# Kernel optimization log

Measured on AMD Instinct MI355X. Metric: run time of the kernel, lower is better.

## Reference

```python
"""Hybrid streaming-encoder trunk with parallel head groups (Hymba-style).

Each of DEPTH layers:
  h   = RMSNorm(x)
  u   = h @ W_in                       # one combined input projection, columns partitioned among groups
  A   = Conformer conv group on u[:, :, conv cols]   (GLU -> causal depthwise conv(31) -> LayerNorm -> swish)
  B   = RetNet retention group on u[:, :, ret cols]  (rotary q/k, chunk-causal multi-scale decay retention
        in chunkwise-recurrent form, per-head RMSNorm, swish output gate)
  x   = x + concat([A, B]) @ W_out     # one output projection
  x   = x + relu(RMSNorm(x) @ W1)^2 @ W2
Final RMSNorm.

Inputs:  x (BATCH, SEQ, D_MODEL) float32 plus per-layer weights stacked on a leading DEPTH axis.
Output:  (BATCH, SEQ, D_MODEL).
Chunk-causality: frames are grouped in chunks of CHUNK; retention lets a frame read its whole chunk
(decay gamma^|i-j| inside the chunk) and all earlier chunks (decay gamma^(n-m)); the depthwise
convolution is left-padded so frame t reads t-30..t only.
"""
import jax, jax.numpy as jnp
from jax import lax

D_MODEL = 1024
BATCH = 2
SEQ = 8192
DEPTH = 2

CHUNK = 64
MIX_WIDTH = D_MODEL
CONV_WIDTH = MIX_WIDTH // 2
RET_WIDTH = MIX_WIDTH - CONV_WIDTH
RET_HEADS = 4
RET_HEAD_DIM = RET_WIDTH // RET_HEADS
CONV_KERNEL = 31
D_FF = 4 * D_MODEL
ROPE_BASE = 10000.0
EPS = 1e-6
IN_WIDTH = 2 * CONV_WIDTH + 4 * RET_WIDTH


def rms_norm(x, g):
    xf = x.astype(jnp.float32)
    y = xf * lax.rsqrt(jnp.mean(xf * xf, axis=-1, keepdims=True) + EPS)
    return (y * g.astype(jnp.float32)).astype(x.dtype)


def layer_norm(x, g, b):
    xf = x.astype(jnp.float32)
    mu = jnp.mean(xf, axis=-1, keepdims=True)
    var = jnp.mean(jnp.square(xf - mu), axis=-1, keepdims=True)
    y = (xf - mu) * lax.rsqrt(var + EPS)
    return (y * g.astype(jnp.float32) + b.astype(jnp.float32)).astype(x.dtype)


def conv_group(u, w_dw, b_dw, ln_g, ln_b):
    a, gate = jnp.split(u, 2, axis=-1)
    h = a * jax.nn.sigmoid(gate)
    h = lax.conv_general_dilated(
        h, w_dw[:, None, :], window_strides=(1,),
        padding=[(CONV_KERNEL - 1, 0)],
        dimension_numbers=("NWC", "WIO", "NWC"),
        feature_group_count=CONV_WIDTH) + b_dw
    h = layer_norm(h, ln_g, ln_b)
    return jax.nn.silu(h)


def rotary(x, cos, sin):
    x1, x2 = jnp.split(x, 2, axis=-1)
    c = cos[None, :, None, :]
    s = sin[None, :, None, :]
    return jnp.concatenate([x1 * c - x2 * s, x1 * s + x2 * c], axis=-1)


def chunk_retention(q, k, v):
    b, s, h, d = q.shape
    n = s // CHUNK
    dt = q.dtype
    q = q.reshape(b, n, CHUNK, h, d)
    k = k.reshape(b, n, CHUNK, h, d)
    v = v.reshape(b, n, CHUNK, h, d)
    log_gamma = jnp.log(1.0 - jnp.exp2(-5.0 - jnp.arange(h, dtype=jnp.float32)))
    idx = jnp.arange(CHUNK, dtype=jnp.float32)
    dist = jnp.abs(idx[:, None] - idx[None, :])
    d_intra = jnp.exp(log_gamma[:, None, None] * dist[None]).astype(dt)
    w_key = jnp.exp(log_gamma[:, None] * (CHUNK - 1 - idx)[None]).astype(dt)
    w_qry = jnp.exp(log_gamma[:, None] * (idx + 1.0)[None]).astype(dt)
    g_chunk = jnp.exp(log_gamma * CHUNK).astype(dt)[None, :, None, None]

    scores = jnp.einsum("bnihd,bnjhd->bnhij", q, k) * d_intra
    o_intra = jnp.einsum("bnhij,bnjhe->bnihe", scores, v)

    kv = jnp.einsum("bnjhd,hj,bnjhe->nbhde", k, w_key, v)

    def step(state, kv_c):
        return state * g_chunk + kv_c, state

    _, s_prev = lax.scan(step, jnp.zeros((b, h, d, d), dt), kv)
    o_inter = jnp.einsum("bnihd,hi,nbhde->bnihe", q, w_qry, s_prev)
    return (o_intra + o_inter).reshape(b, s, h, d)


def retention_group(q, k, v, g, norm_g, cos, sin):
    b, s, _ = q.shape
    q = rotary(q.reshape(b, s, RET_HEADS, RET_HEAD_DIM), cos, sin)
    k = rotary(k.reshape(b, s, RET_HEADS, RET_HEAD_DIM), cos, sin) * (RET_HEAD_DIM ** -0.5)
    v = v.reshape(b, s, RET_HEADS, RET_HEAD_DIM)
    o = chunk_retention(q, k, v)
    o = rms_norm(o, norm_g.reshape(RET_HEADS, RET_HEAD_DIM))
    return o.reshape(b, s, RET_WIDTH) * jax.nn.silu(g)


def setup_inputs(seed: int = 0) -> dict:
    key = jax.random.key(seed)
    ks = jax.random.split(key, 16)
    f32 = jnp.float32
    nrm = lambda k, shape, scale: jax.random.normal(k, shape, f32) * scale
    return {
        "x": nrm(ks[0], (BATCH, SEQ, D_MODEL), 1.0),
        "norm1_g": 1.0 + nrm(ks[1], (DEPTH, D_MODEL), 0.02),
        "w_in": nrm(ks[2], (DEPTH, D_MODEL, IN_WIDTH), D_MODEL ** -0.5),
        "conv_w": nrm(ks[3], (DEPTH, CONV_KERNEL, CONV_WIDTH), CONV_KERNEL ** -0.5),
        "conv_b": nrm(ks[4], (DEPTH, CONV_WIDTH), 0.02),
        "conv_ln_g": 1.0 + nrm(ks[5], (DEPTH, CONV_WIDTH), 0.02),
        "conv_ln_b": nrm(ks[6], (DEPTH, CONV_WIDTH), 0.02),
        "ret_norm_g": 1.0 + nrm(ks[7], (DEPTH, RET_WIDTH), 0.02),
        "w_out": nrm(ks[8], (DEPTH, MIX_WIDTH, D_MODEL), MIX_WIDTH ** -0.5),
        "norm2_g": 1.0 + nrm(ks[9], (DEPTH, D_MODEL), 0.02),
        "w_ff1": nrm(ks[10], (DEPTH, D_MODEL, D_FF), D_MODEL ** -0.5),
        "w_ff2": nrm(ks[11], (DEPTH, D_FF, D_MODEL), D_FF ** -0.5),
        "final_g": 1.0 + nrm(ks[12], (D_MODEL,), 0.02),
    }


def reference(x, norm1_g, w_in, conv_w, conv_b, conv_ln_g, conv_ln_b, ret_norm_g,
              w_out, norm2_g, w_ff1, w_ff2, final_g):
    s = x.shape[1]
    pos = jnp.arange(s, dtype=jnp.float32)
    inv_freq = ROPE_BASE ** (-jnp.arange(0, RET_HEAD_DIM, 2, dtype=jnp.float32) / RET_HEAD_DIM)
    ang = pos[:, None] * inv_freq[None, :]
    cos = jnp.cos(ang).astype(x.dtype)
    sin = jnp.sin(ang).astype(x.dtype)
    split_at = [2 * CONV_WIDTH + i * RET_WIDTH for i in range(4)]

    for l in range(DEPTH):
        h = rms_norm(x, norm1_g[l])
        u = h @ w_in[l]
        u_conv, q, k, v, g = jnp.split(u, split_at, axis=-1)
        a_out = conv_group(u_conv, conv_w[l], conv_b[l], conv_ln_g[l], conv_ln_b[l])
        b_out = retention_group(q, k, v, g, ret_norm_g[l], cos, sin)
        x = x + jnp.concatenate([a_out, b_out], axis=-1) @ w_out[l]
        h = rms_norm(x, norm2_g[l])
        x = x + jnp.square(jax.nn.relu(h @ w_ff1[l])) @ w_ff2[l]
    return rms_norm(x, final_g)
```

## Files before the change

kernel.hip:

```cpp
#include <hip/hip_runtime.h>
#include <hip/hip_cooperative_groups.h>
#include <cstdio>
#include <cstdint>
namespace cg = cooperative_groups;
namespace pg8 {
#define PG8_LAS __attribute__((address_space(3)))
typedef unsigned short bf16_t;
typedef short bf16x8 __attribute__((ext_vector_type(8)));
typedef float f32x4 __attribute__((ext_vector_type(4)));
typedef unsigned u32x4 __attribute__((ext_vector_type(4)));
constexpr int BM = 256, BK = 64, HALF = 128, HTB = HALF * BK * 2  , STAGE_BYTES = 8 * HTB, NXCD = 8, WGM = 8;

__host__ __device__ __forceinline__ int lds_byte(int r, int c) { const int st = (r >> 4) * 2 + (c >> 5), rr = r & 15, cc = c & 31, ob = rr * 64 + cc * 2; return st * 1024 + (ob ^ (((ob >> 9) & 1) << 5)); }
__host__ __device__ __forceinline__ void stage_rc(int b, int& R, int& C) { const int st = b / 1024, sb = b % 1024, swz = sb ^ (((sb >> 9) & 1) << 5); R = (st >> 1) * 16 + swz / 64; C = (st & 1) * 32 + (swz % 64) / 2; }
__host__ __device__ __forceinline__ int perm32(int rho) { const int n = rho >> 4, i = rho & 15; return 8 * (i >> 2) + 4 * n + (i & 3); }

struct Unit { int pm, pn; };
struct Gemm { const bf16_t* A; const bf16_t* Bt; int M, N, K; };

struct StaticOrder {
    int nM, nN, nwg, G, c;
    __host__ __device__ void init(int M, int N, int G_, int c_) { nM = M / BM; nN = N / BM; nwg = nM * nN; G = G_; c = c_; }
    __host__ __device__ bool next(int i, Unit& u) const {
        const long L = (long)i * G + c; if (L >= nwg) return false;
// ... 238 lines not shown
#pragma unroll
        for (int j = 0; j < 4; ++j) { v[j] = xr[64 * j]; s += (v[j].x * v[j].x + v[j].y * v[j].y) + (v[j].z * v[j].z + v[j].w * v[j].w); }
        s = wave_sum(s);
        u32x2* o8 = (u32x2*)(xb + (size_t)m * DM) + lane;
#pragma unroll
        for (int j = 0; j < 4; ++j) { u32x2 w; w.x = pk2(v[j].x, v[j].y); w.y = pk2(v[j].z, v[j].w); o8[64 * j] = w; }
        if (lane == 0) ssq[m] = s;
    }
    const int gt = blockIdx.x * NT + tid, NGT = gridDim.x * NT;
    for (int i = gt; i < 4 * M; i += NGT) ssq[M + i] = 0.f;
    f32x2* cs = (f32x2*)(a.ws + WS_CS);
    for (int i = gt; i < SEQ * 64; i += NGT) { const int pos = i >> 6, f = i & 63;
        const float invf = (float)exp2(-(double)f * (13.287712379549449 / 64.0));
        const float ang = (float)pos * invf;
        double rev = (double)ang * 0.15915494309189535; rev -= floor(rev);
        const float fr = (float)rev;
        cs[i] = (f32x2){__builtin_amdgcn_cosf(fr), __builtin_amdgcn_sinf(fr)}; }
}

__device__ __forceinline__ void conv_tile(const Args& a, int l, int tile, LAS unsigned char* lds, int tid, int lane, int wave) {
    LAS float* H = (LAS float*)lds;
    const bf16* u = (const bf16*)(a.ws + WS_U); bf16* mix = (bf16*)(a.ws + WS_MIX);
    const int b = tile >> 8, t0 = (tile & 255) * 32; const size_t rowbase = (size_t)b * SEQ;
    for (int e = tid; e < 62 * 64; e += NT) {
        const int r = e >> 6, ch = (e & 63) * 8, t = t0 - 30 + r;
        f32x4 h0 = {0.f, 0.f, 0.f, 0.f}, h1 = {0.f, 0.f, 0.f, 0.f};
        if (t >= 0) { const bf16* p = u + (rowbase + t) * INW + ch; const u32x4 av = *(const u32x4*)p, gv = *(const u32x4*)(p + CW);
            h0[0] = bflo(av.x) * fast_sigmoid(bflo(gv.x)); h0[1] = bfhi(av.x) * fast_sigmoid(bfhi(gv.x)); h0[2] = bflo(av.y) * fast_sigmoid(bflo(gv.y)); h0[3] = bfhi(av.y) * fast_sigmoid(bfhi(gv.y));
            h1[0] = bflo(av.z) * fast_sigmoid(bflo(gv.z)); h1[1] = bfhi(av.z) * fast_sigmoid(bfhi(gv.z)); h1[2] = bflo(av.w) * fast_sigmoid(bflo(gv.w)); h1[3] = bfhi(av.w) * fast_sigmoid(bfhi(gv.w)); }
        *(LAS f32x4*)(H + r * 512 + ch) = h0; *(LAS f32x4*)(H + r * 512 + ch + 4) = h1;
    }
    __syncthreads();
    const int cp = tid & 255, rg = tid >> 8;
    const float* cw = a.conv_w + (size_t)l * CK * CW + 2 * cp;
    f32x2 w[CK];
#pragma unroll
    for (int j = 0; j < CK; ++j) w[j] = *(const f32x2*)(cw + j * CW);
    const f32x2 bias = *(const f32x2*)(a.conv_b + l * CW + 2 * cp);
    f32x2 acc[16];
#pragma unroll
    for (int r = 0; r < 16; ++r) acc[r] = bias;
#pragma unroll
    for (int i = 0; i < 46; ++i) { const f32x2 h = *(const LAS f32x2*)(H + (rg * 16 + i) * 512 + 2 * cp);
#pragma unroll
        for (int r = 0; r < 16; ++r) { const int j = i - r; if (j >= 0 && j < CK) acc[r] += w[j] * h; }
        if ((i & 3) == 3) asm volatile("" ::: "memory"); }
    __syncthreads();
#pragma unroll
    for (int r = 0; r < 16; ++r) *(LAS f32x2*)(H + (rg * 16 + r) * 512 + 2 * cp) = acc[r];
    __syncthreads();
    const f32x4 g0 = *(const f32x4*)(a.conv_ln_g + l * CW + 8 * lane), g1 = *(const f32x4*)(a.conv_ln_g + l * CW + 8 * lane + 4);
    const f32x4 b0 = *(const f32x4*)(a.conv_ln_b + l * CW + 8 * lane), b1 = *(const f32x4*)(a.conv_ln_b + l * CW + 8 * lane + 4);
#pragma unroll
    for (int rr = 0; rr < 4; ++rr) { const int r = wave * 4 + rr;
        f32x4 v0 = *(const LAS f32x4*)(H + r * 512 + 8 * lane), v1 = *(const LAS f32x4*)(H + r * 512 + 8 * lane + 4);
        const float mu = wave_sum((v0[0] + v0[1]) + (v0[2] + v0[3]) + (v1[0] + v1[1]) + (v1[2] + v1[3])) * (1.0f / 512.0f);
        v0 = v0 - mu; v1 = v1 - mu;
        const float var = wave_sum((v0[0] * v0[0] + v0[1] * v0[1]) + (v0[2] * v0[2] + v0[3] * v0[3]) + (v1[0] * v1[0] + v1[1] * v1[1]) + (v1[2] * v1[2] + v1[3] * v1[3])) * (1.0f / 512.0f);
        const float rs = __builtin_amdgcn_rsqf(var + 1e-6f);
        v0 = v0 * rs * g0 + b0; v1 = v1 * rs * g1 + b1;
#pragma unroll
        for (int t = 0; t < 4; ++t) { v0[t] = v0[t] * fast_sigmoid(v0[t]); v1[t] = v1[t] * fast_sigmoid(v1[t]); }
        u32x4 o; o.x = pk2(v0[0], v0[1]); o.y = pk2(v0[2], v0[3]); o.z = pk2(v1[0], v1[1]); o.w = pk2(v1[2], v1[3]);
        *(u32x4*)(mix + (rowbase + t0 + r) * DM + 8 * lane) = o; }
    __syncthreads();
}

constexpr int R_QS = 0, R_KS = 17408, R_KT = 34816, R_VT = 53248, R_PS = 71680, R_ST = 80896, R_GP = 115712, R_RED = 116224;
constexpr int QS_LD = 136, KT_LD = 72, PS_LD = 72, ST_LD = 136;

__device__ __forceinline__ void ret_setup_gp(LAS unsigned char* lds, int h, int tid) {
    LAS float* gp = (LAS float*)(lds + R_GP);
    if (tid <= 64) { const float gamma = 1.0f - exp2f(-5.0f - (float)h); gp[tid] = exp2f((float)tid * log2f(gamma)); }
}
template <bool NEED_Q>
__device__ __forceinline__ void ret_load_chunk(const Args& a, LAS unsigned char* lds, size_t row0, int pos0, int h, int tid) {
    const bf16* u = (const bf16*)(a.ws + WS_U); const f32x4* cs = (const f32x4*)(a.ws + WS_CS);
    LAS bf16* Qs = (LAS bf16*)(lds + R_QS); LAS bf16* Ks = (LAS bf16*)(lds + R_KS); LAS bf16* KT = (LAS bf16*)(lds + R_KT); LAS bf16* VT = (LAS bf16*)(lds + R_VT);
    const LAS float* gp = (const LAS float*)(lds + R_GP);
    const int j = tid >> 3, c = tid & 7;
    const bf16* rowp = u + (row0 + j) * INW + h * HD;
    const f32x4* csp = cs + ((size_t)(pos0 + j) * 64 + 8 * c) / 2;
    const f32x4 cs0 = csp[0], cs1 = csp[1], cs2 = csp[2], cs3 = csp[3];
    float co[8] = {cs0[0], cs0[2], cs1[0], cs1[2], cs2[0], cs2[2], cs3[0], cs3[2]};
    float si[8] = {cs0[1], cs0[3], cs1[1], cs1[3], cs2[1], cs2[3], cs3[1], cs3[3]};
    {
        const u32x4 a1 = *(const u32x4*)(rowp + U_K + 8 * c), a2 = *(const u32x4*)(rowp + U_K + 64 + 8 * c);
        float x1[8] = {bflo(a1.x), bfhi(a1.x), bflo(a1.y), bfhi(a1.y), bflo(a1.z), bfhi(a1.z), bflo(a1.w), bfhi(a1.w)};
        float x2[8] = {bflo(a2.x), bfhi(a2.x), bflo(a2.y), bfhi(a2.y), bflo(a2.z), bfhi(a2.z), bflo(a2.w), bfhi(a2.w)};
        const float sc = 0.08838834764831845f, wk = gp[63 - j];
        float y1[8], y2[8];
#pragma unroll
        for (int t = 0; t < 8; ++t) { y1[t] = (x1[t] * co[t] - x2[t] * si[t]) * sc; y2[t] = (x1[t] * si[t] + x2[t] * co[t]) * sc; }
        if (NEED_Q) {
            u32x4 o1, o2; o1.x = pk2(y1[0], y1[1]); o1.y = pk2(y1[2], y1[3]); o1.z = pk2(y1[4], y1[5]); o1.w = pk2(y1[6], y1[7]);
            o2.x = pk2(y2[0], y2[1]); o2.y = pk2(y2[2], y2[3]); o2.z = pk2(y2[4], y2[5]); o2.w = pk2(y2[6], y2[7]);
            *(LAS u32x4*)(Ks + j * QS_LD + 8 * c) = o1; *(LAS u32x4*)(Ks + j * QS_LD + 64 + 8 * c) = o2; }
#pragma unroll
        for (int t = 0; t < 8; ++t) { KT[(8 * c + t) * KT_LD + j] = (bf16)f2bf(y1[t] * wk); KT[(64 + 8 * c + t) * KT_LD + j] = (bf16)f2bf(y2[t] * wk); }
    }
    if (NEED_Q) {
        const u32x4 a1 = *(const u32x4*)(rowp + U_Q + 8 * c), a2 = *(const u32x4*)(rowp + U_Q + 64 + 8 * c);
        float x1[8] = {bflo(a1.x), bfhi(a1.x), bflo(a1.y), bfhi(a1.y), bflo(a1.z), bfhi(a1.z), bflo(a1.w), bfhi(a1.w)};
        float x2[8] = {bflo(a2.x), bfhi(a2.x), bflo(a2.y), bfhi(a2.y), bflo(a2.z), bfhi(a2.z), bflo(a2.w), bfhi(a2.w)};
        float y1[8], y2[8];
#pragma unroll
        for (int t = 0; t < 8; ++t) { y1[t] = x1[t] * co[t] - x2[t] * si[t]; y2[t] = x1[t] * si[t] + x2[t] * co[t]; }
        u32x4 o1, o2; o1.x = pk2(y1[0], y1[1]); o1.y = pk2(y1[2], y1[3]); o1.z = pk2(y1[4], y1[5]); o1.w = pk2(y1[6], y1[7]);
        o2.x = pk2(y2[0], y2[1]); o2.y = pk2(y2[2], y2[3]); o2.z = pk2(y2[4], y2[5]); o2.w = pk2(y2[6], y2[7]);
        *(LAS u32x4*)(Qs + j * QS_LD + 8 * c) = o1; *(LAS u32x4*)(Qs + j * QS_LD + 64 + 8 * c) = o2;
    }
#pragma unroll
    for (int it = 0; it < 2; ++it) { const int idx = tid + NT * it, j2 = idx >> 4, c2 = idx & 15;
        const u32x4 vv = *(const u32x4*)(u + (row0 + j2) * INW + U_V + h * HD + 8 * c2);
        LAS bf16* vt = VT + (8 * c2) * KT_LD + j2;
        vt[0 * KT_LD] = (bf16)(vv.x & 0xffffu); vt[1 * KT_LD] = (bf16)(vv.x >> 16); vt[2 * KT_LD] = (bf16)(vv.y & 0xffffu); vt[3 * KT_LD] = (bf16)(vv.y >> 16);
        vt[4 * KT_LD] = (bf16)(vv.z & 0xffffu); vt[5 * KT_LD] = (bf16)(vv.z >> 16); vt[6 * KT_LD] = (bf16)(vv.w & 0xffffu); vt[7 * KT_LD] = (bf16)(vv.w >> 16); }
}
#define FRAG(base, ld, r, k) (*(const LAS bf16x8*)((base) + (r) * (ld) + (k)))
__device__ __forceinline__ void ret_kv_update(f32x4 (&S)[8], LAS unsigned char* lds, int wave, int fr, int fq) {
    const LAS bf16* KT = (const LAS bf16*)(lds + R_KT); const LAS bf16* VT = (const LAS bf16*)(lds + R_VT); const float g64 = ((const LAS float*)(lds + R_GP))[64];
    const bf16x8 a0 = FRAG(KT, KT_LD, 16 * wave + fr, 8 * fq), a1 = FRAG(KT, KT_LD, 16 * wave + fr, 32 + 8 * fq);
#pragma unroll
    for (int et = 0; et < 8; ++et) { S[et] = S[et] * g64;
        S[et] = __builtin_amdgcn_mfma_f32_16x16x32_bf16(a0, FRAG(VT, KT_LD, 16 * et + fr, 8 * fq), S[et], 0, 0, 0);
        S[et] = __builtin_amdgcn_mfma_f32_16x16x32_bf16(a1, FRAG(VT, KT_LD, 16 * et + fr, 32 + 8 * fq), S[et], 0, 0, 0); }
}
__device__ __forceinline__ void ret_kv_unit(const Args& a, int unit, LAS unsigned char* lds, int tid, int lane, int wave) {
    const int N = unit & 31, bh = unit >> 5, h = bh & 3, b = bh >> 2, fr = lane & 15, fq = lane >> 4;
    if (N == NSUP - 1) return;
    ret_setup_gp(lds, h, tid);
    f32x4 S[8];
#pragma unroll
    for (int et = 0; et < 8; ++et) S[et] = (f32x4){0.f, 0.f, 0.f, 0.f};
    const size_t row0 = (size_t)b * SEQ + (size_t)N * 256;
    for (int c = 0; c < 4; ++c) {
        __syncthreads();
        ret_load_chunk<false>(a, lds, row0 + c * 64, N * 256 + c * 64, h, tid);
        __syncthreads();
        ret_kv_update(S, lds, wave, fr, fq);
    }
    f32x4* kv = (f32x4*)(a.ws + WS_KV) + ((size_t)(unit * 8 + wave) * 8) * 64 + lane;
#pragma unroll
    for (int et = 0; et < 8; ++et) kv[et * 64] = S[et];
    __syncthreads();
}
__device__ __forceinline__ void ret_out_unit(const Args& a, int l, int unit, LAS unsigned char* lds, int tid, int lane, int wave) {
    const int N = unit & 31, bh = unit >> 5, h = bh & 3, b = bh >> 2, fr = lane & 15, fq = lane >> 4;
    const bf16* u = (const bf16*)(a.ws + WS_U); bf16* mix = (bf16*)(a.ws + WS_MIX);
    LAS bf16* Qs = (LAS bf16*)(lds + R_QS); LAS bf16* Ks = (LAS bf16*)(lds + R_KS); LAS bf16* VT = (LAS bf16*)(lds + R_VT);
    LAS bf16* Ps = (LAS bf16*)(lds + R_PS); LAS bf16* ST = (LAS bf16*)(lds + R_ST);
    LAS float* gp = (LAS float*)(lds + R_GP); LAS float* red = (LAS float*)(lds + R_RED);
    __syncthreads();
    ret_setup_gp(lds, h, tid);
    f32x4 S[8];
#pragma unroll
    for (int et = 0; et < 8; ++et) S[et] = (f32x4){0.f, 0.f, 0.f, 0.f};
    { const float gamma = 1.0f - exp2f(-5.0f - (float)h); const float G = exp2f(256.0f * log2f(gamma));
      const f32x4* kv = (const f32x4*)(a.ws + WS_KV) + ((size_t)((unit - N) * 8 + wave) * 8) * 64 + lane;
      for (int Mi = 0; Mi < N; ++Mi) {
#pragma unroll
          for (int et = 0; et < 8; ++et) S[et] = S[et] * G + kv[(size_t)Mi * 4096 + et * 64]; } }
    const size_t row0 = (size_t)b * SEQ + (size_t)N * 256;
    const int it = wave & 3, wh = wave >> 2, il = it * 16 + fr;
    const f32x4 ng[4] = { *(const f32x4*)(a.ret_norm_g + l * CW + h * HD + (4 * wh + 0) * 16 + 4 * fq), *(const f32x4*)(a.ret_norm_g + l * CW + h * HD + (4 * wh + 1) * 16 + 4 * fq),
                          *(const f32x4*)(a.ret_norm_g + l * CW + h * HD + (4 * wh + 2) * 16 + 4 * fq), *(const f32x4*)(a.ret_norm_g + l * CW + h * HD + (4 * wh + 3) * 16 + 4 * fq) };
    for (int c = 0; c < 4; ++c) {
        __syncthreads();
#pragma unroll
        for (int et = 0; et < 8; ++et) { u32x2 w; w.x = pk2(S[et][0], S[et][1]); w.y = pk2(S[et][2], S[et][3]); *(LAS u32x2*)(ST + (16 * et + fr) * ST_LD + 16 * wave + 4 * fq) = w; }
        ret_load_chunk<true>(a, lds, row0 + c * 64, N * 256 + c * 64, h, tid);
        __syncthreads();
#pragma unroll
        for (int jj2 = 0; jj2 < 2; ++jj2) { const int jt = 2 * wh + jj2; f32x4 sc = {0.f, 0.f, 0.f, 0.f};
#pragma unroll
            for (int ks = 0; ks < 4; ++ks) sc = __builtin_amdgcn_mfma_f32_16x16x32_bf16(FRAG(Ks, QS_LD, jt * 16 + fr, ks * 32 + 8 * fq), FRAG(Qs, QS_LD, it * 16 + fr, ks * 32 + 8 * fq), sc, 0, 0, 0);
            float p[4];
#pragma unroll
            for (int r = 0; r < 4; ++r) { const int jl = jt * 16 + 4 * fq + r; const int dd = il > jl ? il - jl : jl - il; p[r] = sc[r] * gp[dd]; }
            u32x2 w; w.x = pk2(p[0], p[1]); w.y = pk2(p[2], p[3]); *(LAS u32x2*)(Ps + il * PS_LD + jt * 16 + 4 * fq) = w; }
        __syncthreads();
        f32x4 o[4]; const float wq = gp[il + 1]; float qs = 0.f;
#pragma unroll
        for (int t = 0; t < 4; ++t) { const int et = 4 * wh + t; f32x4 acc = {0.f, 0.f, 0.f, 0.f};
#pragma unroll
            for (int ks = 0; ks < 4; ++ks) acc = __builtin_amdgcn_mfma_f32_16x16x32_bf16(FRAG(ST, ST_LD, et * 16 + fr, ks * 32 + 8 * fq), FRAG(Qs, QS_LD, it * 16 + fr, ks * 32 + 8 * fq), acc, 0, 0, 0);
            acc = acc * wq;
#pragma unroll
            for (int ks = 0; ks < 2; ++ks) acc = __builtin_amdgcn_mfma_f32_16x16x32_bf16(FRAG(VT, KT_LD, et * 16 + fr, ks * 32 + 8 * fq), FRAG(Ps, PS_LD, it * 16 + fr, ks * 32 + 8 * fq), acc, 0, 0, 0);
            o[t] = acc; qs += (acc[0] * acc[0] + acc[1] * acc[1]) + (acc[2] * acc[2] + acc[3] * acc[3]); }
        qs += __shfl_xor(qs, 16); qs += __shfl_xor(qs, 32);
        if (fq == 0) red[wh * 64 + il] = qs;
        if (c < 3) ret_kv_update(S, lds, wave, fr, fq);
        __syncthreads();
        const float rs = __builtin_amdgcn_rsqf((red[il] + red[64 + il]) * (1.0f / 128.0f) + 1e-6f);
        const size_t row = row0 + c * 64 + il;
#pragma unroll
        for (int t = 0; t < 4; ++t) { const int e0 = (4 * wh + t) * 16 + 4 * fq;
            const u32x2 gv = *(const u32x2*)(u + row * INW + U_G + h * HD + e0);
            const float g0 = bflo(gv.x), g1 = bfhi(gv.x), g2 = bflo(gv.y), g3 = bfhi(gv.y);
            const float y0 = o[t][0] * rs * ng[t][0] * (g0 * fast_sigmoid(g0)), y1 = o[t][1] * rs * ng[t][1] * (g1 * fast_sigmoid(g1));
            const float y2 = o[t][2] * rs * ng[t][2] * (g2 * fast_sigmoid(g2)), y3 = o[t][3] * rs * ng[t][3] * (g3 * fast_sigmoid(g3));
            u32x2 w; w.x = pk2(y0, y1); w.y = pk2(y2, y3); *(u32x2*)(mix + row * DM + CW + h * HD + e0) = w; }
    }
    __syncthreads();
}

__device__ __forceinline__ void final_norm(const Args& a, int lane, int wave) {
    const float* ssq = (const float*)(a.ws + WS_SSQ) + 4 * M;
    const int gw = blockIdx.x * NWAVES + wave, NGW = gridDim.x * NWAVES;
    f32x4 g[4];
#pragma unroll
    for (int j = 0; j < 4; ++j) g[j] = ((const f32x4*)a.final_g)[lane + 64 * j];
    for (int m = gw; m < M; m += NGW) { f32x4* xr = (f32x4*)(a.out + (size_t)m * DM) + lane; const float rs = __builtin_amdgcn_rsqf(ssq[m] * (1.0f / 1024.0f) + 1e-6f);
#pragma unroll
        for (int j = 0; j < 4; ++j) { const f32x4 v = xr[64 * j]; xr[64 * j] = v * rs * g[j]; } }
}

#define RLX_AGENT __ATOMIC_RELAXED, __HIP_MEMORY_SCOPE_AGENT
#define XB_TMO      128
#define XB_XCNT(j)  (256  + 64 * (j))
#define XB_XSUB(j)  (1280 + 64 * (j))
#define XB_XGEN(j)  (2304 + 64 * (j))
// ... 41 lines not shown
        unsigned nloc = b.st[0], nx = b.st[1];
        if (nloc == 0u) { xcd_barrier_complete(bar, b.x, nloc, nx); b.st[0] = nloc; b.st[1] = nx; }
        const unsigned old = xb_add(&bar[XB_XSUB(b.x)], 1u);
        const unsigned gen = old / nloc;
        if (old + 1u == (gen + 1u) * nloc) {
            __builtin_amdgcn_fence(__ATOMIC_RELEASE, "agent");
            asm volatile("s_waitcnt vmcnt(0)" ::: "memory");
            const unsigned og = xb_add(&bar[XB_TOP], 1u);
            const unsigned tg = og / nx;
            if (og + 1u == (tg + 1u) * nx) xb_add(&bar[XB_TOPGEN], 1u);
            else XB_SPIN(xb_ld(&bar[XB_TOPGEN]) == tg, bar);
            __builtin_amdgcn_fence(__ATOMIC_ACQUIRE, "agent");
            xb_add(&bar[XB_XGEN(b.x)], 1u);
            asm volatile("s_waitcnt vmcnt(0)" ::: "memory");
        } else {
            XB_SPIN(xb_ld(&bar[XB_XGEN(b.x)]) == gen, bar);
            __builtin_amdgcn_fence(__ATOMIC_ACQUIRE, "agent");
            asm volatile("s_waitcnt vmcnt(0)" ::: "memory");
        }
    }
    __syncthreads();
}

constexpr int N_PHASES = 2 + 6 * DEPTH;
#ifndef DUP_MASK
#define DUP_MASK 0
#endif
#ifndef PH_MASK
#define PH_MASK 255
#endif
__global__ void __launch_bounds__(NT, 2) fwd_megakernel(Args a) {
    extern __shared__ __attribute__((aligned(16))) unsigned char lds_raw[];
    LAS unsigned char* lds = (LAS unsigned char*)lds_raw;
#define PHASE_TID() int tid = threadIdx.x; asm volatile("" : "+v"(tid)); const int lane = tid & 63, wave = __builtin_amdgcn_readfirstlane(tid >> 6); (void)lane; (void)wave
    const int lo = a.ph_lo, hi = a.ph_hi;
    volatile LAS unsigned* bst = (volatile LAS unsigned*)(lds + LDS_BYTES - 256);
    if (threadIdx.x < 2) bst[threadIdx.x] = 0u;
    __syncthreads();
    XcdBarrier bar; bar.bar = (unsigned*)(a.ws + WS_BAR); bar.x = 0; bar.st = bst;
    if (a.coop) bar = xcd_barrier_post((unsigned*)(a.ws + WS_BAR), bst);
#define IN(k) (lo <= (k) && (k) < hi)
#define SEAM(k) do { if (IN(k) && IN((k) + 1)) { if ((k) == 0) cg::this_grid().sync(); else xcd_barrier(bar); } } while (0)
    float* ssq = (float*)(a.ws + WS_SSQ);
    bf16* xb = (bf16*)(a.ws + WS_XB); bf16* U = (bf16*)(a.ws + WS_U); bf16* MIX = (bf16*)(a.ws + WS_MIX); bf16* HFF = (bf16*)(a.ws + WS_HFF);
    if (IN(0) && (PH_MASK & 1)) for (int rep = 0; rep < ((DUP_MASK & 1) ? 2 : 1); ++rep) { PHASE_TID(); p0_prologue(a, lds, tid, lane, wave); }
    SEAM(0);
    for (int l = 0; l < DEPTH; ++l) {
        const int pb = 1 + 6 * l;
        const unsigned char* wl = a.ws + WS_W + (size_t)l * W_LAYER;
        if (IN(pb + 0) && (PH_MASK & 2)) for (int rep = 0; rep < ((DUP_MASK & 2) ? 2 : 1); ++rep) {
            PHASE_TID(); pg8::Gemm g{xb, (const bf16*)(wl + W_IN), M, INW, DM}; pg8::StaticOrder S; S.init(M, INW, gridDim.x, blockIdx.x);
            pg8::EpiScale<0> E{U, INW, ssq + (2 * l) * M};
            pg8::gemm_phase<pg8::EpiScale<0>, pg8::StaticOrder, true, true>(lds, g, S, E, tid);
        }
        SEAM(pb + 0);
        if (IN(pb + 1) && (PH_MASK & 4)) for (int rep = 0; rep < ((DUP_MASK & 4) ? 2 : 1); ++rep) {
            PHASE_TID();
            for (int it = blockIdx.x; it < 256; it += gridDim.x) ret_kv_unit(a, it, lds, tid, lane, wave);
            asm volatile("" ::: "memory");
            for (int it = blockIdx.x; it < 512; it += gridDim.x) conv_tile(a, l, it, lds, tid, lane, wave);
        }
        SEAM(pb + 1);
        if (IN(pb + 2) && (PH_MASK & 8)) for (int rep = 0; rep < ((DUP_MASK & 8) ? 2 : 1); ++rep) {
            PHASE_TID();
            for (int it = blockIdx.x; it < 256; it += gridDim.x) ret_out_unit(a, l, it, lds, tid, lane, wave);
        }
        SEAM(pb + 2);
        if (IN(pb + 3) && (PH_MASK & 16)) for (int rep = ((DUP_MASK & 16) ? 0 : 1); rep < 2; ++rep) {
            PHASE_TID(); pg8::Gemm g{MIX, (const bf16*)(wl + W_OUT), M, DM, DM}; pg8::StaticOrder S; S.init(M, DM, gridDim.x, blockIdx.x);
            pg8::EpiResid E{(l == 0 && rep == 1) ? a.x : a.out, a.out, xb, rep ? ssq + (2 * l + 1) * M : ssq, rep ? 1.0f : 0.0f};
            pg8::gemm_phase<pg8::EpiResid, pg8::StaticOrder, true, true>(lds, g, S, E, tid);
        }
        SEAM(pb + 3);
        if (IN(pb + 4) && (PH_MASK & 32)) for (int rep = 0; rep < ((DUP_MASK & 32) ? 2 : 1); ++rep) {
            PHASE_TID(); pg8::Gemm g{xb, (const bf16*)(wl + W_1), M, FF, DM}; pg8::StaticOrder S; S.init(M, FF, gridDim.x, blockIdx.x);
            pg8::EpiScale<1> E{HFF, FF, ssq + (2 * l + 1) * M};
            pg8::gemm_phase<pg8::EpiScale<1>, pg8::StaticOrder, true, true>(lds, g, S, E, tid);
        }
        SEAM(pb + 4);
        if (IN(pb + 5) && (PH_MASK & 64)) for (int rep = ((DUP_MASK & 64) ? 0 : 1); rep < 2; ++rep) {
            PHASE_TID(); pg8::Gemm g{HFF, (const bf16*)(wl + W_2), M, DM, FF}; pg8::StaticOrder S; S.init(M, DM, gridDim.x, blockIdx.x);
            pg8::EpiResid E{a.out, a.out, xb, rep ? ssq + (2 * l + 2) * M : ssq, rep ? 1.0f : 0.0f};
            pg8::gemm_phase<pg8::EpiResid, pg8::StaticOrder, true, true>(lds, g, S, E, tid);
        }
        SEAM(pb + 5);
    }
    if (IN(N_PHASES - 1) && (PH_MASK & 128)) { PHASE_TID(); final_norm(a, lane, wave); }
#undef IN
#undef SEAM
}

#ifndef MK_ONE_LAUNCH
#define MK_ONE_LAUNCH 1
#endif
extern "C" void kernel_launch(void* const* d_in, const int* in_sizes, int n_in, void* d_out, int out_size, void* d_ws, size_t ws_size, hipStream_t stream) {
    static int grid = 0;
    if (grid == 0) {
        if (n_in != 13 || in_sizes[0] != M * DM || out_size != M * DM || ws_size < WS_END) { fprintf(stderr, "kernel_launch: unexpected shapes (n_in %d in0 %d out %d ws %zu); nothing launched\n", n_in, n_in > 0 ? in_sizes[0] : -1, out_size, ws_size); grid = -1; return; }
        int dev = 0, cus = 0, per_cu = 0;
        if (hipGetDevice(&dev) != hipSuccess || hipDeviceGetAttribute(&cus, hipDeviceAttributeMultiprocessorCount, dev) != hipSuccess) { grid = -1; return; }
        if (hipFuncSetAttribute((const void*)fwd_megakernel, hipFuncAttributeMaxDynamicSharedMemorySize, LDS_BYTES) != hipSuccess) { fprintf(stderr, "kernel_launch: hipFuncSetAttribute failed\n"); grid = -1; return; }
        if (hipOccupancyMaxActiveBlocksPerMultiprocessor(&per_cu, (const void*)fwd_megakernel, NT, LDS_BYTES) != hipSuccess || per_cu < 1) { fprintf(stderr, "kernel_launch: occupancy query says %d blocks per CU\n", per_cu); per_cu = 1; }
        (void)hipGetLastError();
        grid = cus;
    }
    if (grid < 0) return;
    Args a{};
    a.x = (const float*)d_in[0]; a.norm1_g = (const float*)d_in[1]; a.w_in = (const float*)d_in[2]; a.conv_w = (const float*)d_in[3]; a.conv_b = (const float*)d_in[4];
// ... 15 lines not shown
```

Before: 1.378 ms.

## Prefetch retention chunks, add KV prefix-scan phase, restructure conv sliding window

The retention kernels now issue the global loads for the next 64-row chunk into registers before the current chunk's MFMA work, and the gate loads are hoisted earlier. A new grid-wide phase turns the per-superchunk KV states into prefix sums with a parallel scan, so each output unit reads one precomputed state instead of looping over all earlier superchunks. The depthwise conv batches its global loads and switches to a register sliding window that streams weights from memory rather than holding all 31 weight pairs in registers. This adds one extra grid barrier per layer and changes seam sync selection, which adds synchronisation cost and risk.

```diff
diff --git a/kernel.hip b/kernel.hip
--- a/kernel.hip
+++ b/kernel.hip
@@ -284,29 +284,46 @@
     LAS float* H = (LAS float*)lds;
     const bf16* u = (const bf16*)(a.ws + WS_U); bf16* mix = (bf16*)(a.ws + WS_MIX);
     const int b = tile >> 8, t0 = (tile & 255) * 32; const size_t rowbase = (size_t)b * SEQ;
-    for (int e = tid; e < 62 * 64; e += NT) {
-        const int r = e >> 6, ch = (e & 63) * 8, t = t0 - 30 + r;
-        f32x4 h0 = {0.f, 0.f, 0.f, 0.f}, h1 = {0.f, 0.f, 0.f, 0.f};
-        if (t >= 0) { const bf16* p = u + (rowbase + t) * INW + ch; const u32x4 av = *(const u32x4*)p, gv = *(const u32x4*)(p + CW);
-            h0[0] = bflo(av.x) * fast_sigmoid(bflo(gv.x)); h0[1] = bfhi(av.x) * fast_sigmoid(bfhi(gv.x)); h0[2] = bflo(av.y) * fast_sigmoid(bflo(gv.y)); h0[3] = bfhi(av.y) * fast_sigmoid(bfhi(gv.y));
-            h1[0] = bflo(av.z) * fast_sigmoid(bflo(gv.z)); h1[1] = bfhi(av.z) * fast_sigmoid(bfhi(gv.z)); h1[2] = bflo(av.w) * fast_sigmoid(bflo(gv.w)); h1[3] = bfhi(av.w) * fast_sigmoid(bfhi(gv.w)); }
-        *(LAS f32x4*)(H + r * 512 + ch) = h0; *(LAS f32x4*)(H + r * 512 + ch + 4) = h1;
-    }
-    __syncthreads();
+#pragma unroll
+    for (int hf = 0; hf < 2; ++hf) {
+        u32x4 av[4], gv[4];
+#pragma unroll
+        for (int i4 = 0; i4 < 4; ++i4) { const int e = tid + NT * (4 * hf + i4), r = e >> 6, ch = (e & 63) * 8, t = t0 - 30 + r;
+            av[i4] = (u32x4){0u, 0u, 0u, 0u}; gv[i4] = (u32x4){0u, 0u, 0u, 0u};
+            if (e < 62 * 64 && t >= 0) { const bf16* p = u + (rowbase + t) * INW + ch; av[i4] = *(const u32x4*)p; gv[i4] = *(const u32x4*)(p + CW); } }
+#pragma unroll
+        for (int i4 = 0; i4 < 4; ++i4) { const int e = tid + NT * (4 * hf + i4), r = e >> 6, ch = (e & 63) * 8;
+            if (e < 62 * 64) { f32x4 h0, h1;
+                h0[0] = bflo(av[i4].x) * fast_sigmoid(bflo(gv[i4].x)); h0[1] = bfhi(av[i4].x) * fast_sigmoid(bfhi(gv[i4].x)); h0[2] = bflo(av[i4].y) * fast_sigmoid(bflo(gv[i4].y)); h0[3] = bfhi(av[i4].y) * fast_sigmoid(bfhi(gv[i4].y));
+                h1[0] = bflo(av[i4].z) * fast_sigmoid(bflo(gv[i4].z)); h1[1] = bfhi(av[i4].z) * fast_sigmoid(bfhi(gv[i4].z)); h1[2] = bflo(av[i4].w) * fast_sigmoid(bflo(gv[i4].w)); h1[3] = bfhi(av[i4].w) * fast_sigmoid(bfhi(gv[i4].w));
+                *(LAS f32x4*)(H + r * 512 + ch) = h0; *(LAS f32x4*)(H + r * 512 + ch + 4) = h1; } }
+        asm volatile("" ::: "memory");
+    }
+    __syncthreads();
+    asm volatile("" ::: "memory");
     const int cp = tid & 255, rg = tid >> 8;
     const float* cw = a.conv_w + (size_t)l * CK * CW + 2 * cp;
-    f32x2 w[CK];
-#pragma unroll
-    for (int j = 0; j < CK; ++j) w[j] = *(const f32x2*)(cw + j * CW);
     const f32x2 bias = *(const f32x2*)(a.conv_b + l * CW + 2 * cp);
     f32x2 acc[16];
 #pragma unroll
     for (int r = 0; r < 16; ++r) acc[r] = bias;
-#pragma unroll
-    for (int i = 0; i < 46; ++i) { const f32x2 h = *(const LAS f32x2*)(H + (rg * 16 + i) * 512 + 2 * cp);
-#pragma unroll
-        for (int r = 0; r < 16; ++r) { const int j = i - r; if (j >= 0 && j < CK) acc[r] += w[j] * h; }
-        if ((i & 3) == 3) asm volatile("" ::: "memory"); }
+    {
+        const LAS float* hp = H + (rg * 16) * 512 + 2 * cp;
+        f32x2 win[16];
+#pragma unroll
+        for (int r = 0; r < 16; ++r) win[r] = *(const LAS f32x2*)(hp + r * 512);
+#pragma unroll 4
+        for (int j = 0; j < CK; ++j) {
+            const f32x2 w = *(const f32x2*)(cw + j * CW);
+            const int nr = (16 + j < 46) ? 16 + j : 45;
+            const f32x2 hn = *(const LAS f32x2*)(hp + nr * 512);
+#pragma unroll
+            for (int r = 0; r < 16; ++r) acc[r] += w * win[r];
+#pragma unroll
+            for (int r = 0; r < 15; ++r) win[r] = win[r + 1];
+            win[15] = hn;
+        }
+    }
     __syncthreads();
 #pragma unroll
     for (int r = 0; r < 16; ++r) *(LAS f32x2*)(H + (rg * 16 + r) * 512 + 2 * cp) = acc[r];
@@ -330,58 +347,72 @@
 
 constexpr int R_QS = 0, R_KS = 17408, R_KT = 34816, R_VT = 53248, R_PS = 71680, R_ST = 80896, R_GP = 115712, R_RED = 116224;
 constexpr int QS_LD = 136, KT_LD = 72, PS_LD = 72, ST_LD = 136;
+typedef short s16x4 __attribute__((ext_vector_type(4)));
 
 __device__ __forceinline__ void ret_setup_gp(LAS unsigned char* lds, int h, int tid) {
     LAS float* gp = (LAS float*)(lds + R_GP);
     if (tid <= 64) { const float gamma = 1.0f - exp2f(-5.0f - (float)h); gp[tid] = exp2f((float)tid * log2f(gamma)); }
 }
+#define FRAG(base, ld, r, k) (*(const LAS bf16x8*)((base) + (r) * (ld) + (k)))
+__device__ __forceinline__ bf16x8 frag_tr(const LAS bf16* base, int ld, int k0, int c0, int lane) {
+#ifdef TR_MANUAL
+    { const int fq_ = lane >> 4, fr_ = lane & 15; bf16x8 r;
+#pragma unroll
+      for (int t = 0; t < 8; ++t) r[t] = (short)base[(k0 + 8 * fq_ + t) * ld + c0 + fr_];
+      return r; }
+#endif
+    const int g = lane >> 4, q = (lane & 15) >> 2, p = lane & 3;
+    const LAS bf16* a = base + (k0 + 8 * g + q) * ld + c0 + 4 * p;
+    const s16x4 lo = __builtin_amdgcn_ds_read_tr16_b64_v4i16((LAS s16x4*)a), hi = __builtin_amdgcn_ds_read_tr16_b64_v4i16((LAS s16x4*)(a + 4 * ld));
+    return __builtin_shufflevector(lo, hi, 0, 1, 2, 3, 4, 5, 6, 7);
+}
+struct ChunkRegs { u32x4 k1, k2, q1, q2, v0, v1; f32x4 c0, c1, c2, c3; };
 template <bool NEED_Q>
-__device__ __forceinline__ void ret_load_chunk(const Args& a, LAS unsigned char* lds, size_t row0, int pos0, int h, int tid) {
+__device__ __forceinline__ void ret_issue_loads(ChunkRegs& R, const Args& a, size_t row0, int pos0, int h, int tid) {
     const bf16* u = (const bf16*)(a.ws + WS_U); const f32x4* cs = (const f32x4*)(a.ws + WS_CS);
+    const int j = tid >> 3, c = tid & 7;
+    const bf16* rowp = u + (row0 + j) * INW + h * HD;
+    const f32x4* csp = cs + ((size_t)(pos0 + j) * 64 + 8 * c) / 2;
+    R.k1 = *(const u32x4*)(rowp + U_K + 8 * c); R.k2 = *(const u32x4*)(rowp + U_K + 64 + 8 * c);
+    if (NEED_Q) { R.q1 = *(const u32x4*)(rowp + U_Q + 8 * c); R.q2 = *(const u32x4*)(rowp + U_Q + 64 + 8 * c); }
+    R.c0 = csp[0]; R.c1 = csp[1]; R.c2 = csp[2]; R.c3 = csp[3];
+    R.v0 = *(const u32x4*)(u + (row0 + (tid >> 4)) * INW + U_V + h * HD + 8 * (tid & 15));
+    R.v1 = *(const u32x4*)(u + (row0 + 32 + (tid >> 4)) * INW + U_V + h * HD + 8 * (tid & 15));
+}
+template <bool ROWS, bool TRANS>
+__device__ __forceinline__ void rot_store(LAS bf16* dst, LAS bf16* dstT, int j, int c, float wk, const u32x4 a1, const u32x4 a2, const ChunkRegs& R, float sc) {
+    const float co[8] = {R.c0[0], R.c0[2], R.c1[0], R.c1[2], R.c2[0], R.c2[2], R.c3[0], R.c3[2]};
+    const float si[8] = {R.c0[1], R.c0[3], R.c1[1], R.c1[3], R.c2[1], R.c2[3], R.c3[1], R.c3[3]};
+    const float x1[8] = {bflo(a1.x), bfhi(a1.x), bflo(a1.y), bfhi(a1.y), bflo(a1.z), bfhi(a1.z), bflo(a1.w), bfhi(a1.w)};
+    const float x2[8] = {bflo(a2.x), bfhi(a2.x), bflo(a2.y), bfhi(a2.y), bflo(a2.z), bfhi(a2.z), bflo(a2.w), bfhi(a2.w)};
+    float y1[8], y2[8];
+#pragma unroll
+    for (int t = 0; t < 8; ++t) { y1[t] = (x1[t] * co[t] - x2[t] * si[t]) * sc; y2[t] = (x1[t] * si[t] + x2[t] * co[t]) * sc; }
+    if (ROWS) {
+        u32x4 o1, o2; o1.x = pk2(y1[0], y1[1]); o1.y = pk2(y1[2], y1[3]); o1.z = pk2(y1[4], y1[5]); o1.w = pk2(y1[6], y1[7]);
+        o2.x = pk2(y2[0], y2[1]); o2.y = pk2(y2[2], y2[3]); o2.z = pk2(y2[4], y2[5]); o2.w = pk2(y2[6], y2[7]);
+        *(LAS u32x4*)(dst + j * QS_LD + 8 * c) = o1; *(LAS u32x4*)(dst + j * QS_LD + 64 + 8 * c) = o2; }
+    if (TRANS) {
+#pragma unroll
+        for (int t = 0; t < 8; ++t) { dstT[(8 * c + t) * KT_LD + j] = (bf16)f2bf(y1[t] * wk); dstT[(64 + 8 * c + t) * KT_LD + j] = (bf16)f2bf(y2[t] * wk); } }
+}
+template <bool NEED_Q>
+__device__ __forceinline__ void ret_store_chunk(const ChunkRegs& R, LAS unsigned char* lds, int tid) {
     LAS bf16* Qs = (LAS bf16*)(lds + R_QS); LAS bf16* Ks = (LAS bf16*)(lds + R_KS); LAS bf16* KT = (LAS bf16*)(lds + R_KT); LAS bf16* VT = (LAS bf16*)(lds + R_VT);
     const LAS float* gp = (const LAS float*)(lds + R_GP);
     const int j = tid >> 3, c = tid & 7;
-    const bf16* rowp = u + (row0 + j) * INW + h * HD;
-    const f32x4* csp = cs + ((size_t)(pos0 + j) * 64 + 8 * c) / 2;
-    const f32x4 cs0 = csp[0], cs1 = csp[1], cs2 = csp[2], cs3 = csp[3];
-    float co[8] = {cs0[0], cs0[2], cs1[0], cs1[2], cs2[0], cs2[2], cs3[0], cs3[2]};
-    float si[8] = {cs0[1], cs0[3], cs1[1], cs1[3], cs2[1], cs2[3], cs3[1], cs3[3]};
-    {
-        const u32x4 a1 = *(const u32x4*)(rowp + U_K + 8 * c), a2 = *(const u32x4*)(rowp + U_K + 64 + 8 * c);
-        float x1[8] = {bflo(a1.x), bfhi(a1.x), bflo(a1.y), bfhi(a1.y), bflo(a1.z), bfhi(a1.z), bflo(a1.w), bfhi(a1.w)};
-        float x2[8] = {bflo(a2.x), bfhi(a2.x), bflo(a2.y), bfhi(a2.y), bflo(a2.z), bfhi(a2.z), bflo(a2.w), bfhi(a2.w)};
-        const float sc = 0.08838834764831845f, wk = gp[63 - j];
-        float y1[8], y2[8];
-#pragma unroll
-        for (int t = 0; t < 8; ++t) { y1[t] = (x1[t] * co[t] - x2[t] * si[t]) * sc; y2[t] = (x1[t] * si[t] + x2[t] * co[t]) * sc; }
-        if (NEED_Q) {
-            u32x4 o1, o2; o1.x = pk2(y1[0], y1[1]); o1.y = pk2(y1[2], y1[3]); o1.z = pk2(y1[4], y1[5]); o1.w = pk2(y1[6], y1[7]);
-            o2.x = pk2(y2[0], y2[1]); o2.y = pk2(y2[2], y2[3]); o2.z = pk2(y2[4], y2[5]); o2.w = pk2(y2[6], y2[7]);
-            *(LAS u32x4*)(Ks + j * QS_LD + 8 * c) = o1; *(LAS u32x4*)(Ks + j * QS_LD + 64 + 8 * c) = o2; }
-#pragma unroll
-        for (int t = 0; t < 8; ++t) { KT[(8 * c + t) * KT_LD + j] = (bf16)f2bf(y1[t] * wk); KT[(64 + 8 * c + t) * KT_LD + j] = (bf16)f2bf(y2[t] * wk); }
-    }
-    if (NEED_Q) {
-        const u32x4 a1 = *(const u32x4*)(rowp + U_Q + 8 * c), a2 = *(const u32x4*)(rowp + U_Q + 64 + 8 * c);
-        float x1[8] = {bflo(a1.x), bfhi(a1.x), bflo(a1.y), bfhi(a1.y), bflo(a1.z), bfhi(a1.z), bflo(a1.w), bfhi(a1.w)};
-        float x2[8] = {bflo(a2.x), bfhi(a2.x), bflo(a2.y), bfhi(a2.y), bflo(a2.z), bfhi(a2.z), bflo(a2.w), bfhi(a2.w)};
-        float y1[8], y2[8];
-#pragma unroll
-        for (int t = 0; t < 8; ++t) { y1[t] = x1[t] * co[t] - x2[t] * si[t]; y2[t] = x1[t] * si[t] + x2[t] * co[t]; }
-        u32x4 o1, o2; o1.x = pk2(y1[0], y1[1]); o1.y = pk2(y1[2], y1[3]); o1.z = pk2(y1[4], y1[5]); o1.w = pk2(y1[6], y1[7]);
-        o2.x = pk2(y2[0], y2[1]); o2.y = pk2(y2[2], y2[3]); o2.z = pk2(y2[4], y2[5]); o2.w = pk2(y2[6], y2[7]);
-        *(LAS u32x4*)(Qs + j * QS_LD + 8 * c) = o1; *(LAS u32x4*)(Qs + j * QS_LD + 64 + 8 * c) = o2;
-    }
-#pragma unroll
-    for (int it = 0; it < 2; ++it) { const int idx = tid + NT * it, j2 = idx >> 4, c2 = idx & 15;
-        const u32x4 vv = *(const u32x4*)(u + (row0 + j2) * INW + U_V + h * HD + 8 * c2);
-        LAS bf16* vt = VT + (8 * c2) * KT_LD + j2;
-        vt[0 * KT_LD] = (bf16)(vv.x & 0xffffu); vt[1 * KT_LD] = (bf16)(vv.x >> 16); vt[2 * KT_LD] = (bf16)(vv.y & 0xffffu); vt[3 * KT_LD] = (bf16)(vv.y >> 16);
-        vt[4 * KT_LD] = (bf16)(vv.z & 0xffffu); vt[5 * KT_LD] = (bf16)(vv.z >> 16); vt[6 * KT_LD] = (bf16)(vv.w & 0xffffu); vt[7 * KT_LD] = (bf16)(vv.w >> 16); }
-}
-#define FRAG(base, ld, r, k) (*(const LAS bf16x8*)((base) + (r) * (ld) + (k)))
-__device__ __forceinline__ void ret_kv_update(f32x4 (&S)[8], LAS unsigned char* lds, int wave, int fr, int fq) {
+    rot_store<NEED_Q, true>(Ks, KT, j, c, gp[63 - j], R.k1, R.k2, R, 0.08838834764831845f);
+    if (NEED_Q) rot_store<true, false>(Qs, nullptr, j, c, 1.0f, R.q1, R.q2, R, 1.0f);
+    { const int j2 = tid >> 4, c2 = tid & 15; LAS bf16* vt = VT + (8 * c2) * KT_LD + j2;
+      vt[0 * KT_LD] = (bf16)(R.v0.x & 0xffffu); vt[1 * KT_LD] = (bf16)(R.v0.x >> 16); vt[2 * KT_LD] = (bf16)(R.v0.y & 0xffffu); vt[3 * KT_LD] = (bf16)(R.v0.y >> 16);
+      vt[4 * KT_LD] = (bf16)(R.v0.z & 0xffffu); vt[5 * KT_LD] = (bf16)(R.v0.z >> 16); vt[6 * KT_LD] = (bf16)(R.v0.w & 0xffffu); vt[7 * KT_LD] = (bf16)(R.v0.w >> 16);
+      vt += 32;
+      vt[0 * KT_LD] = (bf16)(R.v1.x & 0xffffu); vt[1 * KT_LD] = (bf16)(R.v1.x >> 16); vt[2 * KT_LD] = (bf16)(R.v1.y & 0xffffu); vt[3 * KT_LD] = (bf16)(R.v1.y >> 16);
+      vt[4 * KT_LD] = (bf16)(R.v1.z & 0xffffu); vt[5 * KT_LD] = (bf16)(R.v1.z >> 16); vt[6 * KT_LD] = (bf16)(R.v1.w & 0xffffu); vt[7 * KT_LD] = (bf16)(R.v1.w >> 16); }
+}
+__device__ __forceinline__ void ret_kv_update(f32x4 (&S)[8], LAS unsigned char* lds, int wave, int lane) {
     const LAS bf16* KT = (const LAS bf16*)(lds + R_KT); const LAS bf16* VT = (const LAS bf16*)(lds + R_VT); const float g64 = ((const LAS float*)(lds + R_GP))[64];
+    const int fr = lane & 15, fq = lane >> 4;
     const bf16x8 a0 = FRAG(KT, KT_LD, 16 * wave + fr, 8 * fq), a1 = FRAG(KT, KT_LD, 16 * wave + fr, 32 + 8 * fq);
 #pragma unroll
     for (int et = 0; et < 8; ++et) { S[et] = S[et] * g64;
@@ -389,23 +420,38 @@
         S[et] = __builtin_amdgcn_mfma_f32_16x16x32_bf16(a1, FRAG(VT, KT_LD, 16 * et + fr, 32 + 8 * fq), S[et], 0, 0, 0); }
 }
 __device__ __forceinline__ void ret_kv_unit(const Args& a, int unit, LAS unsigned char* lds, int tid, int lane, int wave) {
-    const int N = unit & 31, bh = unit >> 5, h = bh & 3, b = bh >> 2, fr = lane & 15, fq = lane >> 4;
+    const int N = unit & 31, bh = unit >> 5, h = bh & 3, b = bh >> 2;
     if (N == NSUP - 1) return;
     ret_setup_gp(lds, h, tid);
     f32x4 S[8];
 #pragma unroll
     for (int et = 0; et < 8; ++et) S[et] = (f32x4){0.f, 0.f, 0.f, 0.f};
     const size_t row0 = (size_t)b * SEQ + (size_t)N * 256;
+    ChunkRegs R; ret_issue_loads<false>(R, a, row0, N * 256, h, tid);
     for (int c = 0; c < 4; ++c) {
         __syncthreads();
-        ret_load_chunk<false>(a, lds, row0 + c * 64, N * 256 + c * 64, h, tid);
+        ret_store_chunk<false>(R, lds, tid);
+        if (c < 3) ret_issue_loads<false>(R, a, row0 + (c + 1) * 64, N * 256 + (c + 1) * 64, h, tid);
         __syncthreads();
-        ret_kv_update(S, lds, wave, fr, fq);
+        ret_kv_update(S, lds, wave, lane);
     }
     f32x4* kv = (f32x4*)(a.ws + WS_KV) + ((size_t)(unit * 8 + wave) * 8) * 64 + lane;
 #pragma unroll
     for (int et = 0; et < 8; ++et) kv[et * 64] = S[et];
     __syncthreads();
+}
+__device__ __forceinline__ void ret_scan(const Args& a, int tid) {
+    for (int gt = blockIdx.x * NT + tid; gt < 8 * 16384; gt += gridDim.x * NT) {
+    const int bh = gt >> 14, e = gt & 16383, h = bh & 3;
+    float* p = (float*)(a.ws + WS_KV) + (size_t)bh * 32 * 16384 + e;
+    const float gamma = 1.0f - exp2f(-5.0f - (float)h); const float G = exp2f(256.0f * log2f(gamma));
+    float v[31];
+#pragma unroll
+    for (int n = 0; n < 31; ++n) v[n] = p[(size_t)n * 16384];
+    float s = 0.f;
+#pragma unroll
+    for (int n = 0; n < 31; ++n) { s = s * G + v[n]; p[(size_t)n * 16384] = s; }
+    }
 }
 __device__ __forceinline__ void ret_out_unit(const Args& a, int l, int unit, LAS unsigned char* lds, int tid, int lane, int wave) {
     const int N = unit & 31, bh = unit >> 5, h = bh & 3, b = bh >> 2, fr = lane & 15, fq = lane >> 4;
@@ -413,17 +459,16 @@
     LAS bf16* Qs = (LAS bf16*)(lds + R_QS); LAS bf16* Ks = (LAS bf16*)(lds + R_KS); LAS bf16* VT = (LAS bf16*)(lds + R_VT);
     LAS bf16* Ps = (LAS bf16*)(lds + R_PS); LAS bf16* ST = (LAS bf16*)(lds + R_ST);
     LAS float* gp = (LAS float*)(lds + R_GP); LAS float* red = (LAS float*)(lds + R_RED);
+    const size_t row0 = (size_t)b * SEQ + (size_t)N * 256;
+    ChunkRegs R; ret_issue_loads<true>(R, a, row0, N * 256, h, tid);
     __syncthreads();
     ret_setup_gp(lds, h, tid);
     f32x4 S[8];
 #pragma unroll
     for (int et = 0; et < 8; ++et) S[et] = (f32x4){0.f, 0.f, 0.f, 0.f};
-    { const float gamma = 1.0f - exp2f(-5.0f - (float)h); const float G = exp2f(256.0f * log2f(gamma));
-      const f32x4* kv = (const f32x4*)(a.ws + WS_KV) + ((size_t)((unit - N) * 8 + wave) * 8) * 64 + lane;
-      for (int Mi = 0; Mi < N; ++Mi) {
-#pragma unroll
-          for (int et = 0; et < 8; ++et) S[et] = S[et] * G + kv[(size_t)Mi * 4096 + et * 64]; } }
-    const size_t row0 = (size_t)b * SEQ + (size_t)N * 256;
+    if (N > 0) { const f32x4* kv = (const f32x4*)(a.ws + WS_KV) + ((size_t)((unit - 1) * 8 + wave) * 8) * 64 + lane;
+#pragma unroll
+        for (int et = 0; et < 8; ++et) S[et] = kv[et * 64]; }
     const int it = wave & 3, wh = wave >> 2, il = it * 16 + fr;
     const f32x4 ng[4] = { *(const f32x4*)(a.ret_norm_g + l * CW + h * HD + (4 * wh + 0) * 16 + 4 * fq), *(const f32x4*)(a.ret_norm_g + l * CW + h * HD + (4 * wh + 1) * 16 + 4 * fq),
                           *(const f32x4*)(a.ret_norm_g + l * CW + h * HD + (4 * wh + 2) * 16 + 4 * fq), *(const f32x4*)(a.ret_norm_g + l * CW + h * HD + (4 * wh + 3) * 16 + 4 * fq) };
@@ -431,7 +476,12 @@
         __syncthreads();
 #pragma unroll
         for (int et = 0; et < 8; ++et) { u32x2 w; w.x = pk2(S[et][0], S[et][1]); w.y = pk2(S[et][2], S[et][3]); *(LAS u32x2*)(ST + (16 * et + fr) * ST_LD + 16 * wave + 4 * fq) = w; }
-        ret_load_chunk<true>(a, lds, row0 + c * 64, N * 256 + c * 64, h, tid);
+        ret_store_chunk<true>(R, lds, tid);
+        const size_t row = row0 + c * 64 + il;
+        u32x2 gv[4];
+#pragma unroll
+        for (int t = 0; t < 4; ++t) gv[t] = *(const u32x2*)(u + row * INW + U_G + h * HD + (4 * wh + t) * 16 + 4 * fq);
+        if (c < 3) ret_issue_loads<true>(R, a, row0 + (c + 1) * 64, N * 256 + (c + 1) * 64, h, tid);
         __syncthreads();
 #pragma unroll
         for (int jj2 = 0; jj2 < 2; ++jj2) { const int jt = 2 * wh + jj2; f32x4 sc = {0.f, 0.f, 0.f, 0.f};
@@ -453,14 +503,12 @@
             o[t] = acc; qs += (acc[0] * acc[0] + acc[1] * acc[1]) + (acc[2] * acc[2] + acc[3] * acc[3]); }
         qs += __shfl_xor(qs, 16); qs += __shfl_xor(qs, 32);
         if (fq == 0) red[wh * 64 + il] = qs;
-        if (c < 3) ret_kv_update(S, lds, wave, fr, fq);
+        if (c < 3) ret_kv_update(S, lds, wave, lane);
         __syncthreads();
         const float rs = __builtin_amdgcn_rsqf((red[il] + red[64 + il]) * (1.0f / 128.0f) + 1e-6f);
-        const size_t row = row0 + c * 64 + il;
 #pragma unroll
         for (int t = 0; t < 4; ++t) { const int e0 = (4 * wh + t) * 16 + 4 * fq;
-            const u32x2 gv = *(const u32x2*)(u + row * INW + U_G + h * HD + e0);
-            const float g0 = bflo(gv.x), g1 = bfhi(gv.x), g2 = bflo(gv.y), g3 = bfhi(gv.y);
+            const float g0 = bflo(gv[t].x), g1 = bfhi(gv[t].x), g2 = bflo(gv[t].y), g3 = bfhi(gv[t].y);
             const float y0 = o[t][0] * rs * ng[t][0] * (g0 * fast_sigmoid(g0)), y1 = o[t][1] * rs * ng[t][1] * (g1 * fast_sigmoid(g1));
             const float y2 = o[t][2] * rs * ng[t][2] * (g2 * fast_sigmoid(g2)), y3 = o[t][3] * rs * ng[t][3] * (g3 * fast_sigmoid(g3));
             u32x2 w; w.x = pk2(y0, y1); w.y = pk2(y2, y3); *(u32x2*)(mix + row * DM + CW + h * HD + e0) = w; }
@@ -548,7 +596,7 @@
     __syncthreads();
 }
 
-constexpr int N_PHASES = 2 + 6 * DEPTH;
+constexpr int N_PHASES = 2 + 7 * DEPTH;
 #ifndef DUP_MASK
 #define DUP_MASK 0
 #endif
@@ -566,13 +614,13 @@
     XcdBarrier bar; bar.bar = (unsigned*)(a.ws + WS_BAR); bar.x = 0; bar.st = bst;
     if (a.coop) bar = xcd_barrier_post((unsigned*)(a.ws + WS_BAR), bst);
 #define IN(k) (lo <= (k) && (k) < hi)
-#define SEAM(k) do { if (IN(k) && IN((k) + 1)) { if ((k) == 0) cg::this_grid().sync(); else xcd_barrier(bar); } } while (0)
+#define SEAM(k) do { if (IN(k) && IN((k) + 1)) { if (a.coop == 2) cg::this_grid().sync(); else xcd_barrier(bar); } } while (0)
     float* ssq = (float*)(a.ws + WS_SSQ);
     bf16* xb = (bf16*)(a.ws + WS_XB); bf16* U = (bf16*)(a.ws + WS_U); bf16* MIX = (bf16*)(a.ws + WS_MIX); bf16* HFF = (bf16*)(a.ws + WS_HFF);
     if (IN(0) && (PH_MASK & 1)) for (int rep = 0; rep < ((DUP_MASK & 1) ? 2 : 1); ++rep) { PHASE_TID(); p0_prologue(a, lds, tid, lane, wave); }
     SEAM(0);
     for (int l = 0; l < DEPTH; ++l) {
-        const int pb = 1 + 6 * l;
+        const int pb = 1 + 7 * l;
         const unsigned char* wl = a.ws + WS_W + (size_t)l * W_LAYER;
         if (IN(pb + 0) && (PH_MASK & 2)) for (int rep = 0; rep < ((DUP_MASK & 2) ? 2 : 1); ++rep) {
             PHASE_TID(); pg8::Gemm g{xb, (const bf16*)(wl + W_IN), M, INW, DM}; pg8::StaticOrder S; S.init(M, INW, gridDim.x, blockIdx.x);
@@ -587,29 +635,31 @@
             for (int it = blockIdx.x; it < 512; it += gridDim.x) conv_tile(a, l, it, lds, tid, lane, wave);
         }
         SEAM(pb + 1);
-        if (IN(pb + 2) && (PH_MASK & 8)) for (int rep = 0; rep < ((DUP_MASK & 8) ? 2 : 1); ++rep) {
+        if (IN(pb + 2)) { PHASE_TID(); ret_scan(a, tid); }
+        SEAM(pb + 2);
+        if (IN(pb + 3) && (PH_MASK & 8)) for (int rep = 0; rep < ((DUP_MASK & 8) ? 2 : 1); ++rep) {
             PHASE_TID();
             for (int it = blockIdx.x; it < 256; it += gridDim.x) ret_out_unit(a, l, it, lds, tid, lane, wave);
         }
-        SEAM(pb + 2);
-        if (IN(pb + 3) && (PH_MASK & 16)) for (int rep = ((DUP_MASK & 16) ? 0 : 1); rep < 2; ++rep) {
+        SEAM(pb + 3);
+        if (IN(pb + 4) && (PH_MASK & 16)) for (int rep = ((DUP_MASK & 16) ? 0 : 1); rep < 2; ++rep) {
             PHASE_TID(); pg8::Gemm g{MIX, (const bf16*)(wl + W_OUT), M, DM, DM}; pg8::StaticOrder S; S.init(M, DM, gridDim.x, blockIdx.x);
             pg8::EpiResid E{(l == 0 && rep == 1) ? a.x : a.out, a.out, xb, rep ? ssq + (2 * l + 1) * M : ssq, rep ? 1.0f : 0.0f};
             pg8::gemm_phase<pg8::EpiResid, pg8::StaticOrder, true, true>(lds, g, S, E, tid);
         }
-        SEAM(pb + 3);
-        if (IN(pb + 4) && (PH_MASK & 32)) for (int rep = 0; rep < ((DUP_MASK & 32) ? 2 : 1); ++rep) {
+        SEAM(pb + 4);
+        if (IN(pb + 5) && (PH_MASK & 32)) for (int rep = 0; rep < ((DUP_MASK & 32) ? 2 : 1); ++rep) {
             PHASE_TID(); pg8::Gemm g{xb, (const bf16*)(wl + W_1), M, FF, DM}; pg8::StaticOrder S; S.init(M, FF, gridDim.x, blockIdx.x);
             pg8::EpiScale<1> E{HFF, FF, ssq + (2 * l + 1) * M};
             pg8::gemm_phase<pg8::EpiScale<1>, pg8::StaticOrder, true, true>(lds, g, S, E, tid);
         }
-        SEAM(pb + 4);
-        if (IN(pb + 5) && (PH_MASK & 64)) for (int rep = ((DUP_MASK & 64) ? 0 : 1); rep < 2; ++rep) {
+        SEAM(pb + 5);
+        if (IN(pb + 6) && (PH_MASK & 64)) for (int rep = ((DUP_MASK & 64) ? 0 : 1); rep < 2; ++rep) {
             PHASE_TID(); pg8::Gemm g{HFF, (const bf16*)(wl + W_2), M, DM, FF}; pg8::StaticOrder S; S.init(M, DM, gridDim.x, blockIdx.x);
             pg8::EpiResid E{a.out, a.out, xb, rep ? ssq + (2 * l + 2) * M : ssq, rep ? 1.0f : 0.0f};
             pg8::gemm_phase<pg8::EpiResid, pg8::StaticOrder, true, true>(lds, g, S, E, tid);
         }
-        SEAM(pb + 5);
+        SEAM(pb + 6);
     }
     if (IN(N_PHASES - 1) && (PH_MASK & 128)) { PHASE_TID(); final_norm(a, lane, wave); }
 #undef IN
```

Result: faster. 1.241 ms (-9.9%).
